# Kernel optimization log

Measured on AMD Instinct MI355X. Metric: run time of the kernel, lower is better.

Reference implementation:

```python
"""Hybrid decoder residual block (Griffin-style gated parallel mixers).

Inputs:  x (BATCH, SEQ, D_MODEL) float32 plus per-layer parameters (leading DEPTH axis).
Output:  (BATCH, SEQ, D_MODEL) float32.

Per layer:
  h  = RMSNorm(x)
  p  = h @ w_in  -> columns split into [SWA q | SWA k | SWA v | MLA q-latent | MLA kv-latent | MLA rope-key | gate_swa | gate_mla]
  A  = sliding-window GQA (window 128) with learned per-head sinks, rotary on full head dim, banded 128-blocks
  B  = multi-head latent attention (low-rank q / kv, decoupled rotary key), causal, swept in 128-query blocks
  y  = sigmoid(gate_swa) * (A @ w_o_swa) + sigmoid(gate_mla) * (B @ w_o_mla)
  x  = x + y @ w_out
  x  = x + SwiGLU(RMSNorm(x))
final RMSNorm.
"""
import jax, jax.numpy as jnp
from jax import lax
import numpy as np

D_MODEL = 1024
BATCH = 8
SEQ = 4096
DEPTH = 1

EPS = 1e-6
ROPE_THETA = 10000.0
BLOCK = 128

HEAD_DIM = 64
SWA_HEADS = 8
SWA_KV_HEADS = 2
SWA_GROUP = SWA_HEADS // SWA_KV_HEADS
WINDOW = 128

MLA_HEADS = 8
MLA_NOPE_DIM = 64
MLA_ROPE_DIM = 32
MLA_V_DIM = 64
MLA_QK_DIM = MLA_NOPE_DIM + MLA_ROPE_DIM
Q_LORA_RANK = 384
KV_LORA_RANK = 256

D_FF = -(-8 * D_MODEL // (3 * 256)) * 256

IN_SIZES = [
    SWA_HEADS * HEAD_DIM,
    SWA_KV_HEADS * HEAD_DIM,
    SWA_KV_HEADS * HEAD_DIM,
    Q_LORA_RANK,
    KV_LORA_RANK,
    MLA_ROPE_DIM,
    D_MODEL,
    D_MODEL,
]
IN_WIDTH = int(sum(IN_SIZES))
IN_OFFSETS = [int(v) for v in np.cumsum(IN_SIZES)[:-1]]


def rmsnorm(x, g):
    xf = x.astype(jnp.float32)
    xf = xf * lax.rsqrt(jnp.mean(xf * xf, axis=-1, keepdims=True) + EPS)
    return (xf * g.astype(jnp.float32)).astype(x.dtype)


def rope_tables(seq, dim):
    inv = ROPE_THETA ** (-jnp.arange(0, dim, 2, dtype=jnp.float32) / dim)
    ang = jnp.arange(seq, dtype=jnp.float32)[:, None] * inv[None, :]
    return jnp.cos(ang)[:, None, :], jnp.sin(ang)[:, None, :]


def apply_rope(x, cos, sin):
    xf = x.astype(jnp.float32)
    x1, x2 = jnp.split(xf, 2, axis=-1)
    out = jnp.concatenate([x1 * cos - x2 * sin, x2 * cos + x1 * sin], axis=-1)
    return out.astype(x.dtype)


def swa_sink_attention(q, k, v, sinks):
    B, S = q.shape[0], q.shape[1]
    nb = S // BLOCK
    qb = q.reshape(B, nb, BLOCK, SWA_KV_HEADS, SWA_GROUP, HEAD_DIM)

    def band(t):
        tp = jnp.pad(t, ((0, 0), (BLOCK, 0), (0, 0), (0, 0)))
        tb = tp.reshape(B, nb + 1, BLOCK, SWA_KV_HEADS, HEAD_DIM)
        return jnp.concatenate([tb[:, :-1], tb[:, 1:]], axis=2)

    kw, vw = band(k), band(v)
    s = jnp.einsum('bnqhgd,bnkhd->bnhgqk', qb, kw,
                   preferred_element_type=jnp.float32) * (HEAD_DIM ** -0.5)
    qi = jnp.arange(BLOCK)[:, None]
    kj = jnp.arange(2 * BLOCK)[None, :]
    diff = qi - kj + BLOCK
    band_ok = (diff >= 0) & (diff < WINDOW)
    kpos = jnp.arange(nb)[:, None] * BLOCK + kj - BLOCK
    mask = band_ok[None] & (kpos >= 0)[:, None, :]
    s = jnp.where(mask[None, :, None, None], s, -jnp.inf)
    sink = sinks.astype(jnp.float32).reshape(1, 1, SWA_KV_HEADS, SWA_GROUP, 1, 1)
    m = jnp.maximum(jnp.max(s, axis=-1, keepdims=True), sink)
    p = jnp.exp(s - m)
    denom = jnp.sum(p, axis=-1, keepdims=True) + jnp.exp(sink - m)
    p = (p / denom).astype(v.dtype)
    o = jnp.einsum('bnhgqk,bnkhd->bnqhgd', p, vw)
    return o.reshape(B, S, SWA_HEADS * HEAD_DIM)


def mla_attention(q_nope, q_rope, k_nope, k_rope, v):
    B, S = q_nope.shape[0], q_nope.shape[1]
    nb = S // BLOCK
    scale = MLA_QK_DIM ** -0.5
    kpos = jnp.arange(S)

    def to_blocks(t):
        return jnp.moveaxis(t.reshape(B, nb, BLOCK, *t.shape[2:]), 1, 0)

    def one_block(args):
        qn, qr, n = args
        s = (jnp.einsum('bqhd,bkhd->bhqk', qn, k_nope, preferred_element_type=jnp.float32)
             + jnp.einsum('bqhr,bkr->bhqk', qr, k_rope, preferred_element_type=jnp.float32)) * scale
        qpos = n * BLOCK + jnp.arange(BLOCK)
        causal = kpos[None, :] <= qpos[:, None]
        s = jnp.where(causal[None, None], s, -jnp.inf)
        p = jax.nn.softmax(s, axis=-1).astype(v.dtype)
        return jnp.einsum('bhqk,bkhd->bqhd', p, v)

    o = lax.map(one_block, (to_blocks(q_nope), to_blocks(q_rope), jnp.arange(nb)))
    return jnp.moveaxis(o, 0, 1).reshape(B, S, MLA_HEADS * MLA_V_DIM)


def setup_inputs(seed: int = 0) -> dict:
    key = jax.random.key(seed)
    ks = jax.random.split(key, 17)
    f32 = jnp.float32

    def w(k, shape, fan_in):
        return jax.random.normal(k, shape, f32) * (fan_in ** -0.5)

    def gain(k, shape):
        return 1.0 + 0.02 * jax.random.normal(k, shape, f32)

    L = DEPTH
    return {
        "x": jax.random.normal(ks[0], (BATCH, SEQ, D_MODEL), f32),
        "mix_norm_g": gain(ks[1], (L, D_MODEL)),
        "w_in": w(ks[2], (L, D_MODEL, IN_WIDTH), D_MODEL),
        "swa_sinks": 0.5 * jax.random.normal(ks[3], (L, SWA_HEADS), f32),
        "q_norm_g": gain(ks[4], (L, Q_LORA_RANK)),
        "w_uq": w(ks[5], (L, Q_LORA_RANK, MLA_HEADS * MLA_QK_DIM), Q_LORA_RANK),
        "kv_norm_g": gain(ks[6], (L, KV_LORA_RANK)),
        "w_ukv": w(ks[7], (L, KV_LORA_RANK, MLA_HEADS * (MLA_NOPE_DIM + MLA_V_DIM)), KV_LORA_RANK),
        "w_o_swa": w(ks[8], (L, SWA_HEADS * HEAD_DIM, D_MODEL), SWA_HEADS * HEAD_DIM),
        "w_o_mla": w(ks[9], (L, MLA_HEADS * MLA_V_DIM, D_MODEL), MLA_HEADS * MLA_V_DIM),
        "w_out": w(ks[10], (L, D_MODEL, D_MODEL), D_MODEL),
        "ffn_norm_g": gain(ks[11], (L, D_MODEL)),
        "w_gate": w(ks[12], (L, D_MODEL, D_FF), D_MODEL),
        "w_up": w(ks[13], (L, D_MODEL, D_FF), D_MODEL),
        "w_down": w(ks[14], (L, D_FF, D_MODEL), D_FF),
        "final_norm_g": gain(ks[15], (D_MODEL,)),
    }


def reference(x, mix_norm_g, w_in, swa_sinks, q_norm_g, w_uq, kv_norm_g, w_ukv,
              w_o_swa, w_o_mla, w_out, ffn_norm_g, w_gate, w_up, w_down, final_norm_g):
    B, S = x.shape[0], x.shape[1]
    cos_a, sin_a = rope_tables(S, HEAD_DIM)
    cos_b, sin_b = rope_tables(S, MLA_ROPE_DIM)

    for l in range(DEPTH):
        h = rmsnorm(x, mix_norm_g[l])
        proj = h @ w_in[l]
        qa, ka, va, q_lat, kv_lat, k_r, g_a, g_b = jnp.split(proj, IN_OFFSETS, axis=-1)

        qa = apply_rope(qa.reshape(B, S, SWA_HEADS, HEAD_DIM), cos_a, sin_a)
        ka = apply_rope(ka.reshape(B, S, SWA_KV_HEADS, HEAD_DIM), cos_a, sin_a)
        va = va.reshape(B, S, SWA_KV_HEADS, HEAD_DIM)
        o_a = swa_sink_attention(qa, ka, va, swa_sinks[l])

        cq = rmsnorm(q_lat, q_norm_g[l])
        qb = (cq @ w_uq[l]).reshape(B, S, MLA_HEADS, MLA_QK_DIM)
        q_nope, q_rope = jnp.split(qb, [MLA_NOPE_DIM], axis=-1)
        q_rope = apply_rope(q_rope, cos_b, sin_b)
        ckv = rmsnorm(kv_lat, kv_norm_g[l])
        kvb = (ckv @ w_ukv[l]).reshape(B, S, MLA_HEADS, MLA_NOPE_DIM + MLA_V_DIM)
        k_nope, vb = jnp.split(kvb, [MLA_NOPE_DIM], axis=-1)
        k_rope = apply_rope(k_r[:, :, None, :], cos_b, sin_b)[:, :, 0, :]
        o_b = mla_attention(q_nope, q_rope, k_nope, k_rope, vb)

        y = jax.nn.sigmoid(g_a) * (o_a @ w_o_swa[l]) + jax.nn.sigmoid(g_b) * (o_b @ w_o_mla[l])
        x = x + y @ w_out[l]

        h = rmsnorm(x, ffn_norm_g[l])
        x = x + (jax.nn.silu(h @ w_gate[l]) * (h @ w_up[l])) @ w_down[l]

    return rmsnorm(x, final_norm_g)
```

## Files before the change

### kernel.hip

```cpp
#include <hip/hip_runtime.h>
#include <hip/hip_cooperative_groups.h>
#include <cstdio>
#include <cstdint>
namespace cg = cooperative_groups;

#ifndef REP_P0
#define REP_P0 1
#endif
#ifndef REP_P1
#define REP_P1 1
#endif
#ifndef REP_P2
#define REP_P2 1
#endif
#ifndef REP_MLA
#define REP_MLA 1
#endif
#ifndef REP_SWA
#define REP_SWA 1
#endif
#ifndef REP_P7
#define REP_P7 1
#endif
#ifndef REP_P8
#define REP_P8 1
#endif
#ifndef REP_BAR
#define REP_BAR 1
#endif
#ifndef REP_P4
#define REP_P4 1
#endif
#ifndef REP_P5
#define REP_P5 1
#endif
#ifndef REP_P6
#define REP_P6 1
#endif
#ifndef MK_N_LAUNCHES
#define MK_N_LAUNCHES 1
#endif

#define LAS __attribute__((address_space(3)))
#define GAS __attribute__((address_space(1)))
typedef unsigned short bf16_t;
typedef short bf16x8 __attribute__((ext_vector_type(8)));
typedef short s16x4 __attribute__((ext_vector_type(4)));
typedef float f32x2 __attribute__((ext_vector_type(2)));
typedef float f32x4 __attribute__((ext_vector_type(4)));
typedef float f32x16 __attribute__((ext_vector_type(16)));
typedef unsigned u32x2 __attribute__((ext_vector_type(2)));
typedef unsigned u32x4 __attribute__((ext_vector_type(4)));
typedef __bf16 bf16x2_t __attribute__((ext_vector_type(2)));

constexpr int NB = 8, SEQ = 4096, T = NB * SEQ, DM = 1024, DFF = 2816;
constexpr int INW = 3488, NV1 = 3584;
constexpr int O_QA = 0, O_KA = 512, O_VA = 640, O_QL = 768, O_KVL = 1152, O_KR = 1408, O_GA = 1440, O_GB = 2464;
constexpr float EPS = 1e-6f;
constexpr float LOG2E = 1.4426950408889634f;
constexpr float QA_SCALE = 0.125f * LOG2E;
constexpr float QM_SCALE = 0.10206207261596577f * LOG2E;

constexpr size_t MiB = 1u << 20;
constexpr size_t WS_W1T = 0 * MiB, WS_WUQT = 7 * MiB, WS_WUKVT = 8 * MiB, WS_WOT = 9 * MiB, WS_WOUTT = 11 * MiB, WS_WGUT = 13 * MiB, WS_WDT = 24 * MiB;
constexpr size_t WS_TAB = 30 * MiB;
constexpr size_t WS_SSQ = 32 * MiB;
constexpr size_t WS_XN = 38 * MiB;
constexpr size_t WS_SG = 102 * MiB;
constexpr size_t WS_QA = 230 * MiB;
constexpr size_t WS_KA = 262 * MiB, WS_VA = 270 * MiB;
constexpr size_t WS_QLAT = 278 * MiB, WS_KVLAT = 302 * MiB;
constexpr size_t WS_QM = 318 * MiB, WS_KM = 366 * MiB;
constexpr size_t WS_VM = 414 * MiB, WS_OB = 446 * MiB;
constexpr size_t WS_CTL = 478 * MiB, CTL_BYTES = 16384;
constexpr size_t WS_OA = 479 * MiB;
constexpr size_t WS_END = 511 * MiB;
constexpr size_t WS_Y = WS_QM;
constexpr size_t WS_X2 = WS_QLAT;
constexpr size_t WS_HDN = WS_SG;
static_assert(WS_HDN + (size_t)T * DFF * 2 <= WS_QLAT && WS_Y + (size_t)T * DM * 2 <= WS_VM, "overlays");

constexpr int NWAVES = 8;
constexpr int RING_BYTES = 131072, MISC_OFF = RING_BYTES + 320, LDS_BYTES = 147456;

__device__ __forceinline__ unsigned cvtpk(float lo, float hi) { f32x2 v = {lo, hi}; bf16x2_t b = __builtin_convertvector(v, bf16x2_t); return __builtin_bit_cast(unsigned, b); }
__device__ __forceinline__ u32x4 pack8(f32x4 a, f32x4 b) { u32x4 w; w.x = cvtpk(a[0], a[1]); w.y = cvtpk(a[2], a[3]); w.z = cvtpk(b[0], b[1]); w.w = cvtpk(b[2], b[3]); return w; }
__device__ __forceinline__ u32x2 pack4(f32x4 a) { u32x2 w; w.x = cvtpk(a[0], a[1]); w.y = cvtpk(a[2], a[3]); return w; }
__device__ __forceinline__ float bf_lo(unsigned w) { return __uint_as_float(w << 16); }
__device__ __forceinline__ float bf_hi(unsigned w) { return __uint_as_float(w & 0xffff0000u); }
__device__ __forceinline__ float sigmoidf_fast(float x) { return __builtin_amdgcn_rcpf(1.0f + __builtin_amdgcn_exp2f(-x * LOG2E)); }
__device__ __forceinline__ float wave_sum(float v) {
#pragma unroll
    for (int o = 1; o < 64; o <<= 1) v += __shfl_xor(v, o);
    return v;
}
__device__ __forceinline__ float sumsq4(f32x4 a) { return (a[0] * a[0] + a[1] * a[1]) + (a[2] * a[2] + a[3] * a[3]); }

namespace pg8 {
constexpr int BM = 256, BK = 64, HALF = 128, HTB = HALF * BK * 2, STAGE_BYTES = 8 * HTB, NXCD = 8, WGM = 8;
__host__ __device__ __forceinline__ int lds_byte(int r, int c) { const int st = (r >> 4) * 2 + (c >> 5), rr = r & 15, cc = c & 31, ob = rr * 64 + cc * 2; return st * 1024 + (ob ^ (((ob >> 9) & 1) << 5)); }
__host__ __device__ __forceinline__ void stage_rc(int b, int& R, int& C) { const int st = b / 1024, sb = b % 1024, swz = sb ^ (((sb >> 9) & 1) << 5); R = (st >> 1) * 16 + swz / 64; C = (st & 1) * 32 + (swz % 64) / 2; }
__host__ __device__ __forceinline__ int perm32(int rho) { const int n = rho >> 4, i = rho & 15; return 8 * (i >> 2) + 4 * n + (i & 3); }

struct Unit { int pm, pn, part; };
struct Gemm { const bf16_t* A; const bf16_t* Bt; int lda, ldb, K; size_t tstepA; };

struct TileOrder {
    int nM, nN, nwg, G, c;
    __device__ void init(int nM_, int nN_, int G_, int c_) { nM = nM_; nN = nN_; nwg = nM * nN; G = G_; c = c_; }
    __device__ bool tile(int i, int& pm, int& pn) const {
        const long L = (long)i * G + c; if (L >= nwg) return false;
        int wgid = (int)L; { const int q = nwg / NXCD, r = nwg % NXCD, xcd = wgid % NXCD, off = wgid / NXCD; wgid = (xcd < r ? xcd * (q + 1) : r * (q + 1) + (xcd - r) * q) + off; }
        const int nig = WGM * nN, gid = wgid / nig, fm = gid * WGM, gsz = (nM - fm) < WGM ? (nM - fm) : WGM;
        pm = fm + ((wgid % nig) % gsz); pn = (wgid % nig) / gsz; return true;
    }
};
struct SchedPlain {
    TileOrder o; const Gemm g;
    __device__ bool next(int i, Unit& u) const { u.part = 0; return o.tile(i, u.pm, u.pn); }
    __device__ __forceinline__ void ptrs(const Unit& u, const char*& a, const char*& b) const { a = (const char*)g.A + (size_t)u.pm * g.tstepA; b = (const char*)g.Bt + (size_t)u.pn * BM * g.ldb * 2; }
    __device__ __forceinline__ bool keep(const Unit&) const { return false; }
};
struct SchedPair {
    TileOrder o; const bf16_t* A0; const bf16_t* A1; const bf16_t* Bt; int lda, ldb, K;
    __device__ bool next(int i, Unit& u) const { u.part = i & 1; return o.tile(i >> 1, u.pm, u.pn); }
    __device__ __forceinline__ void ptrs(const Unit& u, const char*& a, const char*& b) const { a = (const char*)(u.part ? A1 : A0) + (size_t)u.pm * BM * lda * 2; b = (const char*)Bt + (size_t)u.pn * BM * ldb * 2 + (size_t)u.part * K * 2; }
    __device__ __forceinline__ bool keep(const Unit& u) const { return u.part == 0; }
};

template <class Epi, class Sched, bool ALIGN_EPI, bool SP2>
__device__ __forceinline__ void gemm_phase(LAS unsigned char* lds, const int lda, const int ldb, const int K, const Sched& S, const Epi& E, const int kstepA_ = BK * 2) {
    const int tid = threadIdx.x, wid = __builtin_amdgcn_readfirstlane(tid >> 6), lane = tid & 63, wr = wid >> 2, wc = wid & 3, fr = lane & 15, fq = lane >> 4;
    const int nt = K / BK;
    unsigned voffA[2], voffB[2];
#pragma unroll
    for (int i = 0; i < 2; ++i) { int R, C; stage_rc(tid * 16 + i * 8192, R, C); const int Rb = (R & ~31) + perm32(R & 31);
        voffA[i] = (unsigned)(R * lda + C) * 2u; voffB[i] = (unsigned)(Rb * ldb + C) * 2u; }
    const size_t kstep = (size_t)(BK * 2), kstepA = (size_t)kstepA_;
    const size_t hstepA = (size_t)HALF * lda * 2, hstepB = (size_t)HALF * ldb * 2;
    const unsigned ldsw = (unsigned)wid * 1024u;
    const int aoff = lds_byte(wr * 64 + fr, fq * 8), boff = lds_byte(wc * 32 + fr, fq * 8);
#define PG8_SA(b, h) (((b) * 2 + (h)) * HTB)
#define PG8_SB(b, h) ((4 + (b) * 2 + (h)) * HTB)
#define PG8_STAGE(bufoff, gbase, voff) do { _Pragma("unroll") for (int _i = 0; _i < 2; ++_i) \
        __builtin_amdgcn_global_load_lds((const unsigned*)((const char*)(gbase) + (voff)[_i]), (LAS unsigned*)(lds + (bufoff) + ldsw + _i * 8192), 16, 0, 0); } while (0)
#define PG8_LDA(dst, b, h) do { _Pragma("unroll") for (int m = 0; m < 4; ++m) _Pragma("unroll") for (int k = 0; k < 2; ++k) dst[m][k] = *(const LAS bf16x8*)(lds + PG8_SA(b, h) + aoff + m * 2048 + k * 1024); } while (0)
#define PG8_LDB(dst, b, h) do { _Pragma("unroll") for (int n = 0; n < 2; ++n) _Pragma("unroll") for (int k = 0; k < 2; ++k) dst[n][k] = *(const LAS bf16x8*)(lds + PG8_SB(b, h) + boff + n * 2048 + k * 1024); } while (0)
#define PG8_MMA(ai, bj, At, Bt) do { __builtin_amdgcn_s_setprio(1); _Pragma("unroll") for (int m = 0; m < 4; ++m) _Pragma("unroll") for (int n = 0; n < 2; ++n) _Pragma("unroll") for (int k = 0; k < 2; ++k) \
        acc[ai][bj][m][n] = __builtin_amdgcn_mfma_f32_16x16x32_bf16(Bt[n][k], At[m][k], acc[ai][bj][m][n], 0, 0, 0); __builtin_amdgcn_s_setprio(0); } while (0)
#define PG8_WAIT_V(n) asm volatile("s_waitcnt vmcnt(" #n ")" ::: "memory")
#define PG8_WAIT_L(n) asm volatile("s_waitcnt lgkmcnt(" #n ")" ::: "memory")
#define PG8_BAR __builtin_amdgcn_s_barrier()
#define PG8_SCHED __builtin_amdgcn_sched_barrier(0)
    Unit cur, nxt; int ui = 0;
    if (!S.next(0, cur)) return;
    f32x4 acc[2][2][4][2];
#pragma unroll
    for (int a = 0; a < 2; ++a)
#pragma unroll
        for (int b = 0; b < 2; ++b)
#pragma unroll
            for (int m = 0; m < 4; ++m)
#pragma unroll
                for (int n = 0; n < 2; ++n) acc[a][b][m][n] = (f32x4){0.f, 0.f, 0.f, 0.f};
    bf16x8 At[4][2], B0[2][2], B1[2][2];
    const char* cA; const char* cB; S.ptrs(cur, cA, cB);
    if constexpr (SP2) {
        PG8_STAGE(PG8_SB(0, 0), cB, voffB); PG8_STAGE(PG8_SB(0, 1), cB + hstepB, voffB); PG8_STAGE(PG8_SA(0, 0), cA, voffA); PG8_STAGE(PG8_SA(0, 1), cA + hstepA, voffA);
        if (wr == 1) PG8_BAR;
        PG8_WAIT_V(2); PG8_BAR;
        PG8_STAGE(PG8_SB(1, 0), cB + kstep, voffB); PG8_STAGE(PG8_SA(1, 0), cA + kstepA, voffA); PG8_STAGE(PG8_SB(1, 1), cB + hstepB + kstep, voffB);
        PG8_WAIT_V(6); PG8_BAR;
    } else {
        PG8_STAGE(PG8_SB(0, 0), cB, voffB); PG8_STAGE(PG8_SA(0, 0), cA, voffA); PG8_STAGE(PG8_SB(0, 1), cB + hstepB, voffB); PG8_STAGE(PG8_SA(0, 1), cA + hstepA, voffA);
        if (wr == 1) PG8_BAR;
        PG8_WAIT_V(4); PG8_BAR;
        PG8_STAGE(PG8_SB(1, 0), cB + kstep, voffB); PG8_STAGE(PG8_SA(1, 0), cA + kstepA, voffA); PG8_STAGE(PG8_SB(1, 1), cB + hstepB + kstep, voffB);
        PG8_WAIT_V(6); PG8_BAR;
    }
    for (;;) {
        const bool has_next = S.next(ui + 1, nxt);
        const char* nA = cA; const char* nB = cB; if (has_next) S.ptrs(nxt, nA, nB);
#pragma unroll 1
        for (int t = 0; t < nt; t += 2) {
            const bool last = (t == nt - 2);
            const char* a1 = cA + (size_t)(t + 1) * kstepA;
            const char* a2 = last ? nA : cA + (size_t)(t + 2) * kstepA; const char* b2 = last ? nB : cB + (size_t)(t + 2) * kstep;
            const char* a3 = a2 + kstepA; const char* b3 = b2 + kstep;
            if constexpr (SP2) {
            PG8_LDB(B0, 0, 0); PG8_LDB(B1, 0, 1); PG8_SCHED; PG8_LDA(At, 0, 0); PG8_STAGE(PG8_SA(1, 1), a1 + hstepA, voffA);
            PG8_WAIT_V(8); PG8_WAIT_L(0); PG8_BAR; PG8_MMA(0, 0, At, B0); PG8_MMA(0, 1, At, B1); PG8_BAR; PG8_SCHED;
            PG8_LDA(At, 0, 1); PG8_STAGE(PG8_SB(0, 0), b2, voffB); PG8_STAGE(PG8_SB(0, 1), b2 + hstepB, voffB); PG8_STAGE(PG8_SA(0, 0), a2, voffA);
            PG8_WAIT_V(8); PG8_WAIT_L(0); PG8_BAR; PG8_MMA(1, 0, At, B0); PG8_MMA(1, 1, At, B1); PG8_BAR; PG8_SCHED;
            PG8_LDB(B0, 1, 0); PG8_LDB(B1, 1, 1); PG8_SCHED; PG8_LDA(At, 1, 0); PG8_STAGE(PG8_SA(0, 1), a2 + hstepA, voffA);
            PG8_WAIT_V(8); PG8_WAIT_L(0); PG8_BAR; PG8_MMA(0, 0, At, B0); PG8_MMA(0, 1, At, B1); PG8_BAR; PG8_SCHED;
            PG8_LDA(At, 1, 1); PG8_STAGE(PG8_SB(1, 0), b3, voffB); PG8_STAGE(PG8_SB(1, 1), b3 + hstepB, voffB); PG8_STAGE(PG8_SA(1, 0), a3, voffA);
            PG8_WAIT_V(8); PG8_WAIT_L(0); PG8_BAR; PG8_MMA(1, 0, At, B0); PG8_MMA(1, 1, At, B1); PG8_BAR; PG8_SCHED;
            } else {
            PG8_LDB(B0, 0, 0); PG8_SCHED; PG8_LDA(At, 0, 0); PG8_STAGE(PG8_SA(1, 1), a1 + hstepA, voffA);
            PG8_WAIT_L(8); PG8_BAR; PG8_WAIT_L(0); PG8_MMA(0, 0, At, B0); PG8_BAR; PG8_SCHED;
            PG8_LDB(B1, 0, 1); PG8_STAGE(PG8_SB(0, 0), b2, voffB);
            PG8_BAR; PG8_WAIT_L(0); PG8_MMA(0, 1, At, B1); PG8_BAR;
// ... 116 lines not shown
                }
        }
    }
};

struct EpiUQ {
    bf16_t* QM; const float* SSQ_Q; const float *cosB, *sinB;
    __device__ __forceinline__ void operator()(f32x4 (&acc)[2][2][4][2], const Unit& u, int wr, int wc, int fr, int fq) const {
        const int pn = u.pn, rbase = u.pm * 256 + wr * 64 + fr;
#pragma unroll
        for (int ai = 0; ai < 2; ++ai)
#pragma unroll
            for (int m = 0; m < 4; ++m) {
                const int r = rbase + ai * 128 + m * 16, pos = r & (SEQ - 1);
                const f32x4 sa = *(const f32x4*)(SSQ_Q + (size_t)r * 8), sb = *(const f32x4*)(SSQ_Q + (size_t)r * 8 + 4);
                const float ss = ((sa[0] + sa[1]) + (sa[2] + sa[3])) + ((sb[0] + sb[1]) + (sb[2] + sb[3]));
                const float rs = __builtin_amdgcn_rsqf(ss * (1.0f / 384.0f) + EPS) * QM_SCALE;
                if (pn < 2) {
#pragma unroll
                    for (int bj = 0; bj < 2; ++bj)
                        *(u32x4*)(QM + (size_t)r * 768 + (4 * pn + 2 * bj + (wc >> 1)) * 96 + 32 * (wc & 1) + 8 * fq) = pack8(acc[ai][bj][m][0] * rs, acc[ai][bj][m][1] * rs);
                } else {
                    const int i0 = 4 * fq;
                    const f32x4 c4 = *(const f32x4*)(cosB + pos * 16 + i0), s4 = *(const f32x4*)(sinB + pos * 16 + i0);
#pragma unroll
                    for (int bj = 0; bj < 2; ++bj) {
                        const f32x4 x1 = acc[ai][bj][m][0] * rs, x2 = acc[ai][bj][m][1] * rs;
                        bf16_t* dst = QM + (size_t)r * 768 + (4 * bj + wc) * 96 + 64 + i0;
                        *(u32x2*)dst = pack4(x1 * c4 - x2 * s4); *(u32x2*)(dst + 16) = pack4(x2 * c4 + x1 * s4);
                    }
                }
                asm volatile("" ::: "memory");
            }
    }
};
struct EpiUKV {
    bf16_t *KM, *VM; const float* SSQ_KV;
    __device__ __forceinline__ void operator()(f32x4 (&acc)[2][2][4][2], const Unit& u, int wr, int wc, int fr, int fq) const {
        const int pn = u.pn, rbase = u.pm * 256 + wr * 64 + fr;
#pragma unroll
        for (int ai = 0; ai < 2; ++ai)
#pragma unroll
            for (int m = 0; m < 4; ++m) {
                const int r = rbase + ai * 128 + m * 16;
                const f32x4 sa = *(const f32x4*)(SSQ_KV + (size_t)r * 4);
                const float rs = __builtin_amdgcn_rsqf(((sa[0] + sa[1]) + (sa[2] + sa[3])) * (1.0f / 256.0f) + EPS);
#pragma unroll
                for (int bj = 0; bj < 2; ++bj) {
                    const int h = 4 * (pn & 1) + 2 * bj + (wc >> 1), d = 32 * (wc & 1) + 8 * fq;
                    bf16_t* dst = (pn < 2) ? KM + (size_t)r * 768 + h * 96 + d : VM + (size_t)r * 512 + h * 64 + d;
                    *(u32x4*)dst = pack8(acc[ai][bj][m][0] * rs, acc[ai][bj][m][1] * rs);
                }
                asm volatile("" ::: "memory");
            }
    }
};
struct EpiGate {
    const bf16_t* SG; bf16_t* Y;
    __device__ __forceinline__ void operator()(f32x4 (&acc)[2][2][4][2], const Unit& u, int wr, int wc, int fr, int fq) const {
        const int rbase = u.pm * 256 + wr * 64 + fr, cb = u.pn * 256 + 32 * wc + 8 * fq;
#pragma unroll
        for (int ai = 0; ai < 2; ++ai)
#pragma unroll
            for (int m = 0; m < 4; ++m) {
                const int r = rbase + ai * 128 + m * 16;
#pragma unroll
                for (int bj = 0; bj < 2; ++bj) {
                    const int c = cb + 128 * bj;
                    const u32x4 wb = *(const u32x4*)(SG + (size_t)r * 2048 + 1024 + c);
                    f32x4 b0 = {bf_lo(wb.x), bf_hi(wb.x), bf_lo(wb.y), bf_hi(wb.y)}, b1 = {bf_lo(wb.z), bf_hi(wb.z), bf_lo(wb.w), bf_hi(wb.w)};
                    if (u.part == 0) {
                        const u32x4 wa = *(const u32x4*)(SG + (size_t)r * 2048 + c);
                        const f32x4 a0 = {bf_lo(wa.x), bf_hi(wa.x), bf_lo(wa.y), bf_hi(wa.y)}, a1 = {bf_lo(wa.z), bf_hi(wa.z), bf_lo(wa.w), bf_hi(wa.w)};
#pragma unroll
                        for (int e = 0; e < 4; ++e) { acc[ai][bj][m][0][e] *= a0[e] * __builtin_amdgcn_rcpf(b0[e]); acc[ai][bj][m][1][e] *= a1[e] * __builtin_amdgcn_rcpf(b1[e]); }
                    } else {
                        *(u32x4*)(Y + (size_t)r * 1024 + c) = pack8(acc[ai][bj][m][0] * b0, acc[ai][bj][m][1] * b1);
                    }
                }
            }
    }
};
struct EpiRes1 {
    const float* X; float* OUT; bf16_t* X1B; float* SSQ;
    __device__ __forceinline__ void operator()(f32x4 (&acc)[2][2][4][2], const Unit& u, int wr, int wc, int fr, int fq) const {
        const int rbase = u.pm * 256 + wr * 64 + fr, cb = u.pn * 256 + 32 * wc + 8 * fq;
#pragma unroll
        for (int ai = 0; ai < 2; ++ai)
#pragma unroll
            for (int m = 0; m < 4; ++m) {
                const int r = rbase + ai * 128 + m * 16; float q = 0.f;
#pragma unroll
                for (int bj = 0; bj < 2; ++bj) {
                    const size_t o = (size_t)r * 1024 + cb + 128 * bj;
                    const f32x4 v0 = *(const f32x4*)(X + o) + acc[ai][bj][m][0], v1 = *(const f32x4*)(X + o + 4) + acc[ai][bj][m][1];
                    *(f32x4*)(OUT + o) = v0; *(f32x4*)(OUT + o + 4) = v1; *(u32x4*)(X1B + o) = pack8(v0, v1);
                    q += sumsq4(v0) + sumsq4(v1);
                }
                q += __shfl_xor(q, 16); q += __shfl_xor(q, 32);
                if (fq == 0) SSQ[(size_t)r * 16 + 4 * u.pn + wc] = q;
            }
    }
};
struct EpiSwiglu {
    const float* SSQ; bf16_t* HDN;
    __device__ __forceinline__ void operator()(f32x4 (&acc)[2][2][4][2], const Unit& u, int wr, int wc, int fr, int fq) const {
        const int rbase = u.pm * 256 + wr * 64 + fr, cb = u.pn * 128 + 32 * wc + 8 * fq;
#pragma unroll
        for (int ai = 0; ai < 2; ++ai)
#pragma unroll
            for (int m = 0; m < 4; ++m) {
                const int r = rbase + ai * 128 + m * 16;
                float ss = 0.f;
#pragma unroll
                for (int i = 0; i < 4; ++i) { const f32x4 s4 = *(const f32x4*)(SSQ + (size_t)r * 16 + 4 * i); ss += (s4[0] + s4[1]) + (s4[2] + s4[3]); }
                const float rs = __builtin_amdgcn_rsqf(ss * (1.0f / 1024.0f) + EPS);
                f32x4 h0, h1;
#pragma unroll
                for (int e = 0; e < 4; ++e) {
                    const float g0 = acc[ai][0][m][0][e] * rs, g1 = acc[ai][0][m][1][e] * rs;
                    h0[e] = g0 * sigmoidf_fast(g0) * (acc[ai][1][m][0][e] * rs); h1[e] = g1 * sigmoidf_fast(g1) * (acc[ai][1][m][1][e] * rs);
                }
                *(u32x4*)(HDN + (((size_t)u.pm * (DFF / 64) + (cb >> 6)) * 256 + (r & 255)) * 64 + (cb & 63)) = pack8(h0, h1);
            }
    }
};
struct EpiRes2 {
    const float* X1; float* OUT; float* SSQ;
    __device__ __forceinline__ void operator()(f32x4 (&acc)[2][2][4][2], const Unit& u, int wr, int wc, int fr, int fq) const {
        const int rbase = u.pm * 256 + wr * 64 + fr, cb = u.pn * 256 + 32 * wc + 8 * fq;
#pragma unroll
        for (int ai = 0; ai < 2; ++ai)
#pragma unroll
            for (int m = 0; m < 4; ++m) {
                const int r = rbase + ai * 128 + m * 16; float q = 0.f;
#pragma unroll
                for (int bj = 0; bj < 2; ++bj) {
                    const size_t o = (size_t)r * 1024 + cb + 128 * bj;
                    const f32x4 v0 = *(const f32x4*)(X1 + o) + acc[ai][bj][m][0], v1 = *(const f32x4*)(X1 + o + 4) + acc[ai][bj][m][1];
                    *(f32x4*)(OUT + o) = v0; *(f32x4*)(OUT + o + 4) = v1;
                    q += sumsq4(v0) + sumsq4(v1);
                }
                q += __shfl_xor(q, 16); q += __shfl_xor(q, 32);
                if (fq == 0) SSQ[(size_t)r * 16 + 4 * u.pn + wc] = q;
            }
    }
};

namespace att {
constexpr int KSLOT = 12288, VSLOT = 8192, NKSL = 2, NVSL = 3;
constexpr int LDS_K = 0, LDS_V = NKSL * KSLOT, LDS_WS = LDS_V + NVSL * VSLOT, LDS_OST = LDS_WS + NWAVES * 256, LDS_TOTAL = LDS_OST + NWAVES * 4096;
static_assert(LDS_TOTAL <= RING_BYTES, "attention LDS");
constexpr float THR = 6.0f;
__device__ __forceinline__ int crow(int r, int hi) { return (r & 3) + 8 * (r >> 2) + 4 * hi; }
__device__ __forceinline__ void glds16(const void* g, unsigned lds_base) {
    unsigned sv; asm volatile("s_mov_b32 %0, m0\n\ts_mov_b32 m0, %2\n\ts_nop 0\n\tglobal_load_lds_dwordx4 %1, off\n\ts_mov_b32 m0, %0" : "=&s"(sv) : "v"(g), "s"(lds_base) : "memory"); }
#define ATT_WAIT_BAR() asm volatile("s_waitcnt vmcnt(0) lgkmcnt(0)\n\ts_barrier" ::: "memory")
#define MX3(a, b, c) __builtin_fmaxf(__builtin_fmaxf((a), (b)), (c))
__device__ __forceinline__ float rowmax(const f32x16& p0, const f32x16& p1) {
    float a = MX3(p0[0], p0[1], p1[0]), b = MX3(p0[2], p0[3], p1[1]); a = MX3(a, p1[2], p1[3]);
#pragma unroll
    for (int r = 4; r < 16; r += 4) { a = MX3(a, p0[r], p0[r + 1]); b = MX3(b, p0[r + 2], p0[r + 3]); a = MX3(a, p1[r], p1[r + 1]); b = MX3(b, p1[r + 2], p1[r + 3]); }
    float m = __builtin_fmaxf(a, b); auto rr = __builtin_amdgcn_permlane32_swap(__float_as_uint(m), __float_as_uint(m), false, false);
    return __builtin_fmaxf(__uint_as_float(rr[0]), __uint_as_float(rr[1])); }
typedef short v4i16_t __attribute__((ext_vector_type(4)));
__device__ __forceinline__ s16x4 vtr(const LAS char* p) { return __builtin_bit_cast(s16x4, __builtin_amdgcn_ds_read_tr16_b64_v4i16((LAS v4i16_t*)p)); }

template <int DQK, bool SWA>
__device__ __forceinline__ void unit(const bf16_t* Qw, int qpitch, const bf16_t* Kb, int kpitch, const bf16_t* Vb, int vpitch, bf16_t* Ow, int opitch,
                                     int pos0, int t0, int t1, int band_from, float m_init, float l_init, LAS unsigned char* lds) {
    constexpr int NKS = DQK / 16, NCH = DQK / 8;
    constexpr bool FIRST_REF = !SWA;
    const int tid = threadIdx.x, lane = tid & 63, r32 = lane & 31, hi = lane >> 5; const int wid = __builtin_amdgcn_readfirstlane(tid >> 6);
#ifndef ATT_LATE
#define ATT_LATE (wid >= 4)
#endif
    const bool late = ATT_LATE;
    const unsigned lds0 = (unsigned)(uintptr_t)lds;
    LAS float* wsf = (LAS float*)(lds + LDS_WS) + wid * 64;
    const bf16_t* ksrc = Kb + (size_t)lane * kpitch + wid * 8;
    const bf16_t* vsrc = Vb + (size_t)(16 * (wid & 3) + (lane >> 2)) * vpitch + (wid >> 2) * 32 + (lane & 3) * 8;
    const unsigned kdst = lds0 + LDS_K + wid * 1024, vdst = lds0 + LDS_V + wid * 1024;
#define ATT_DMA(t, ks, vs) do { glds16(ksrc + (size_t)(t) * 64 * kpitch, (unsigned)__builtin_amdgcn_readfirstlane(kdst + (ks) * KSLOT)); \
        if (NCH > 8 && wid + 8 < NCH) glds16(ksrc + (size_t)(t) * 64 * kpitch + 64, (unsigned)__builtin_amdgcn_readfirstlane(kdst + (ks) * KSLOT + 8192)); \
        glds16(vsrc + (size_t)(t) * 64 * vpitch, (unsigned)__builtin_amdgcn_readfirstlane(vdst + (vs) * VSLOT)); } while (0)
    ATT_DMA(t0, 0, 0);
    bf16x8 qr[NKS];
#pragma unroll
    for (int d0 = 0; d0 < NKS; ++d0) qr[d0] = *(const bf16x8*)(Qw + (size_t)r32 * qpitch + d0 * 16 + hi * 8);
    float mrun = FIRST_REF ? 0.f : m_init, l_reg = (hi == 0) ? l_init : 0.f; f32x16 o[2]; o[0] = f32x16{}; o[1] = f32x16{};
    f32x16 negm;
#pragma unroll
    for (int r = 0; r < 16; ++r) negm[r] = -mrun;
    asm volatile("" : "+v"(negm));
    const int qpos = pos0 + r32;
    f32x16 p0, p1;
    const LAS char* vlane = (const LAS char*)(lds + LDS_V) + ((lane >> 4) & 1) * 32 + (lane & 3) * 8 + (4 * hi + ((lane & 15) >> 2)) * 64;
    const LAS unsigned char* klane = lds + LDS_K + hi * 1024 + r32 * 16;

#define ATT_QK(ks) do { const LAS unsigned char* kb_ = klane + (ks) * KSLOT; bf16x8 kf[2 * NKS]; \
        _Pragma("unroll") for (int d0 = 0; d0 < NKS; ++d0) { kf[2 * d0] = *(const LAS bf16x8*)(kb_ + d0 * 2048); kf[2 * d0 + 1] = *(const LAS bf16x8*)(kb_ + d0 * 2048 + 512); } \
        __builtin_amdgcn_sched_barrier(0); \
        _Pragma("unroll") for (int d0 = 0; d0 < NKS; ++d0) { \
            if (d0 == 0) { p0 = __builtin_amdgcn_mfma_f32_32x32x16_bf16(kf[0], qr[0], negm, 0, 0, 0); p1 = __builtin_amdgcn_mfma_f32_32x32x16_bf16(kf[1], qr[0], negm, 0, 0, 0); } \
            else { p0 = __builtin_amdgcn_mfma_f32_32x32x16_bf16(kf[2 * d0], qr[d0], p0, 0, 0, 0); p1 = __builtin_amdgcn_mfma_f32_32x32x16_bf16(kf[2 * d0 + 1], qr[d0], p1, 0, 0, 0); } } } while (0)
#define ATT_SMPV(tt, vs) do { \
        const LAS char* vp = vlane + (vs) * VSLOT; s16x4 vlo[8], vhh[8]; \
        _Pragma("unroll") for (int i_ = 0; i_ < 8; ++i_) { vlo[i_] = vtr(vp + (i_ >> 2) * 4096 + (i_ & 3) * 1024); vhh[i_] = vtr(vp + (i_ >> 2) * 4096 + (i_ & 3) * 1024 + 512); } \
        __builtin_amdgcn_sched_barrier(0); \
        if (SWA || (tt) >= band_from) { const int kb0 = (tt) * 64 + 4 * hi; \
            _Pragma("unroll") for (int r = 0; r < 16; ++r) { const int kv = kb0 + (r & 3) + 8 * (r >> 2); \
                bool ok0 = kv <= qpos, ok1 = kv + 32 <= qpos; if (SWA) { ok0 = ok0 && (kv > qpos - 128); ok1 = ok1 && (kv + 32 > qpos - 128); } \
                if (!ok0) p0[r] = -__builtin_inff(); if (!ok1) p1[r] = -__builtin_inff(); } } \
        const float rm = rowmax(p0, p1); \
        const bool first_ = FIRST_REF && (tt) == t0; \
        if (first_ || __any(rm > THR)) { \
            const float dl = first_ ? rm : __builtin_fmaxf(rm, 0.f); mrun += dl; \
            _Pragma("unroll") for (int r = 0; r < 16; ++r) { p0[r] -= dl; p1[r] -= dl; } \
            _Pragma("unroll") for (int r = 0; r < 16; ++r) negm[r] = -mrun; \
            asm volatile("" : "+v"(negm)); \
            if (!first_) { const float f = __builtin_amdgcn_exp2f(-dl); l_reg *= f; if (hi == 0) wsf[r32] = f; \
                _Pragma("unroll") for (int r = 0; r < 16; ++r) { const float fr_ = wsf[crow(r, hi)]; o[0][r] *= fr_; o[1][r] *= fr_; } } } \
// ... 133 lines not shown
    for (int j = 0; j < 4; ++j) { const int n = (lane >> 3) + 8 * j; const LAS float* s = scr + (8 * c) * 33 + n;
        u32x4 o; o.x = cvtpk(s[0 * 33], s[1 * 33]); o.y = cvtpk(s[2 * 33], s[3 * 33]); o.z = cvtpk(s[4 * 33], s[5 * 33]); o.w = cvtpk(s[6 * 33], s[7 * 33]);
        *(u32x4*)(dst + (size_t)n * ldd + k0 + 8 * c) = o; }
    asm volatile("s_waitcnt lgkmcnt(0)" ::: "memory");
}

__device__ __forceinline__ void tr_item(const float* W, int ldw, int sc, const float* gain, int k0, bf16_t* dst, int ldd, LAS float* scr, int lane) {
    if (gain) tr_item_t<true>(W, ldw, sc, gain, k0, dst, ldd, scr, lane); else tr_item_t<false>(W, ldw, sc, gain, k0, dst, ldd, scr, lane);
}

__global__ void __launch_bounds__(NWAVES * 64, 2) fwd_kernel(Args args) {
    extern __shared__ __attribute__((aligned(16))) unsigned char lds_raw[];
    LAS unsigned char* lds = (LAS unsigned char*)lds_raw;
    const int tid = threadIdx.x, lane = tid & 63, wave = __builtin_amdgcn_readfirstlane(tid >> 6);
    const int G = gridDim.x, bx = blockIdx.x;
    const int vcu = (G % 8 == 0) ? (bx % 8) * (G / 8) + bx / 8 : bx;
    unsigned char* ws = args.ws;
    const float* X = args.in[0]; float* OUT = args.out;
    bf16_t* W1T = (bf16_t*)(ws + WS_W1T); bf16_t* WUQT = (bf16_t*)(ws + WS_WUQT); bf16_t* WUKVT = (bf16_t*)(ws + WS_WUKVT); bf16_t* WOT = (bf16_t*)(ws + WS_WOT);
    bf16_t* WOUTT = (bf16_t*)(ws + WS_WOUTT); bf16_t* WGUT = (bf16_t*)(ws + WS_WGUT); bf16_t* WDT = (bf16_t*)(ws + WS_WDT);
    float* cosA = (float*)(ws + WS_TAB); float* sinA = cosA + SEQ * 32; float* cosB = sinA + SEQ * 32; float* sinB = cosB + SEQ * 16;
    float* SSQ_Q = (float*)(ws + WS_SSQ); float* SSQ_KV = SSQ_Q + (size_t)T * 8; float* SSQ_X1 = SSQ_KV + (size_t)T * 4; float* SSQ_X2 = SSQ_X1 + (size_t)T * 16;
    bf16_t* XN = (bf16_t*)(ws + WS_XN); bf16_t* SG = (bf16_t*)(ws + WS_SG); bf16_t* QA = (bf16_t*)(ws + WS_QA); bf16_t* KA = (bf16_t*)(ws + WS_KA); bf16_t* VA = (bf16_t*)(ws + WS_VA);
    bf16_t* QLAT = (bf16_t*)(ws + WS_QLAT); bf16_t* KVLAT = (bf16_t*)(ws + WS_KVLAT); bf16_t* QM = (bf16_t*)(ws + WS_QM); bf16_t* KM = (bf16_t*)(ws + WS_KM);
    bf16_t* VM = (bf16_t*)(ws + WS_VM); bf16_t* OB = (bf16_t*)(ws + WS_OB); bf16_t* OA = (bf16_t*)(ws + WS_OA); bf16_t* Y = (bf16_t*)(ws + WS_Y); bf16_t* HDN = (bf16_t*)(ws + WS_HDN); float* X2 = (float*)(ws + WS_X2);
    const int lo = args.ph_lo, hi = args.ph_hi;
#ifndef PHASE_MASK
#define PHASE_MASK 0x1ff
#endif
#define IN(k) (((PHASE_MASK >> (k)) & 1) && lo <= (k) && (k) < hi)
#if MK_N_LAUNCHES == 1
    for (int u = tid; u < 32; u += NWAVES * 64) ((LAS unsigned*)(lds + MISC_OFF))[u] = 0u;
    __syncthreads();
    const XcdBarrier bar = xcd_barrier_post((unsigned*)(ws + WS_CTL), (volatile LAS unsigned*)(lds + MISC_OFF) + 8);
#define GRID_BAR() do { for (int rb_ = 0; rb_ < REP_BAR; ++rb_) xcd_barrier(bar); } while (0)
#else
#define GRID_BAR() do {} while (0)
#endif

    if (IN(0)) {
      for (int rep_ = 0; rep_ < REP_P0; ++rep_) {
        LAS float* scr = (LAS float*)(lds + wave * 16384);
        const int gw = vcu * NWAVES + wave, NGW = G * NWAVES;
        constexpr int I_W1 = (DM / 64) * (NV1 / 32), I_UQ = (384 / 64) * (768 / 32), I_UKV = (256 / 64) * (1024 / 32), I_O = (512 / 64) * (1024 / 32), I_OUT = (DM / 64) * (DM / 32),
                      I_GU = (DM / 64) * (2 * DFF / 32), I_D = (DFF / 64) * (DM / 32);
        constexpr int NITEMS = I_W1 + I_UQ + I_UKV + 2 * I_O + I_OUT + I_GU + I_D;
        const int ln = lane & 31;
        for (int it = gw; it < NITEMS; it += NGW) {
            int r = it;
            if (r < I_W1) { const int nblk = NV1 / 32, kb = r / nblk, nb = r % nblk; tr_item(args.in[2], INW, src_w1(nb * 32 + ln), nullptr, kb * 64, W1T + (size_t)nb * 32 * DM, DM, scr, lane); continue; } r -= I_W1;
            if (r < I_UQ) { const int nblk = 768 / 32, kb = r / nblk, nb = r % nblk; tr_item(args.in[5], 768, src_uq(nb * 32 + ln), args.in[4], kb * 64, WUQT + (size_t)nb * 32 * 384, 384, scr, lane); continue; } r -= I_UQ;
            if (r < I_UKV) { const int nblk = 1024 / 32, kb = r / nblk, nb = r % nblk; tr_item(args.in[7], 1024, src_ukv(nb * 32 + ln), args.in[6], kb * 64, WUKVT + (size_t)nb * 32 * 256, 256, scr, lane); continue; } r -= I_UKV;
            if (r < I_O) { const int nblk = 1024 / 32, kb = r / nblk, nb = r % nblk; tr_item(args.in[8], DM, nb * 32 + ln, nullptr, kb * 64, WOT + (size_t)nb * 32 * 1024, 1024, scr, lane); continue; } r -= I_O;
            if (r < I_O) { const int nblk = 1024 / 32, kb = r / nblk, nb = r % nblk; tr_item(args.in[9], DM, nb * 32 + ln, nullptr, kb * 64, WOT + (size_t)nb * 32 * 1024 + 512, 1024, scr, lane); continue; } r -= I_O;
            if (r < I_OUT) { const int nblk = DM / 32, kb = r / nblk, nb = r % nblk; tr_item(args.in[10], DM, nb * 32 + ln, nullptr, kb * 64, WOUTT + (size_t)nb * 32 * DM, DM, scr, lane); continue; } r -= I_OUT;
            if (r < I_GU) { const int nblk = 2 * DFF / 32, kb = r / nblk, nb = r % nblk; const int v = nb * 32, pn = v >> 8, bj = (v >> 7) & 1, c = 128 * pn + (v & 127) + ln;
                            tr_item(bj ? args.in[13] : args.in[12], DFF, c, args.in[11], kb * 64, WGUT + (size_t)v * DM, DM, scr, lane); continue; } r -= I_GU;
            { const int nblk = DM / 32, kb = r / nblk, nb = r % nblk; tr_item(args.in[14], DM, nb * 32 + ln, nullptr, kb * 64, WDT + (size_t)nb * 32 * DFF, DFF, scr, lane); }
        }
        for (int i = (vcu * NWAVES + wave) * 64 + lane; i < SEQ * 32; i += G * NWAVES * 64) {
            { const int p = i >> 5, j = i & 31; const double a = (double)p * pow(10000.0, -(double)j / 32.0); cosA[i] = (float)cos(a); sinA[i] = (float)sin(a); }
            if (i < SEQ * 16) { const int p = i >> 4, j = i & 15; const double a = (double)p * pow(10000.0, -(double)j / 16.0); cosB[i] = (float)cos(a); sinB[i] = (float)sin(a); }
        }
        const float* g1 = args.in[1];
        f32x4 gv[4];
#pragma unroll
        for (int j = 0; j < 4; ++j) gv[j] = *(const f32x4*)(g1 + 4 * lane + 256 * j);
        for (int m = gw; m < T; m += NGW) {
            const f32x4* xr = (const f32x4*)(X + (size_t)m * DM) + lane;
            f32x4 v[4]; float s = 0.f;
#pragma unroll
            for (int j = 0; j < 4; ++j) { v[j] = xr[64 * j]; s += sumsq4(v[j]); }
            const float rs = 1.0f / sqrtf(wave_sum(s) * (1.0f / DM) + EPS);
            u32x2* o8 = (u32x2*)(XN + (size_t)m * DM) + lane;
#pragma unroll
            for (int j = 0; j < 4; ++j) o8[64 * j] = pack4(v[j] * rs * gv[j]);
        }
      }
        if (IN(1)) GRID_BAR();
    }

    if (IN(1)) {
        pg8::Gemm g{XN, W1T, DM, DM, DM, (size_t)256 * DM * 2};
        pg8::SchedPlain S{{}, g}; S.o.init(T / 256, NV1 / 256, G, bx);
        EpiProj E{QA, KA, VA, QLAT, KVLAT, KM, SG, SSQ_Q, SSQ_KV, cosA, sinA, cosB, sinB};
        pg8::gemm_phase<EpiProj, pg8::SchedPlain, true, true>(lds, DM, DM, DM, S, E);
        if (REP_P1 > 1) pg8::gemm_phase<EpiProj, pg8::SchedPlain, true, true>(lds, DM, DM, DM, S, E);
        if (IN(2)) GRID_BAR();
    }

    if (IN(2)) {
        { pg8::Gemm g{QLAT, WUQT, 384, 384, 384, (size_t)256 * 384 * 2};
          pg8::SchedPlain S{{}, g}; S.o.init(T / 256, 3, G, bx);
          EpiUQ E{QM, SSQ_Q, cosB, sinB};
          pg8::gemm_phase<EpiUQ, pg8::SchedPlain, true, true>(lds, 384, 384, 384, S, E);
          if (REP_P2 > 1) pg8::gemm_phase<EpiUQ, pg8::SchedPlain, true, true>(lds, 384, 384, 384, S, E); }
        { pg8::Gemm g{KVLAT, WUKVT, 256, 256, 256, (size_t)256 * 256 * 2};
          pg8::SchedPlain S{{}, g}; S.o.init(T / 256, 4, G, (G - 1) - bx);
          EpiUKV E{KM, VM, SSQ_KV};
          pg8::gemm_phase<EpiUKV, pg8::SchedPlain, true, true>(lds, 256, 256, 256, S, E);
          if (REP_P2 > 1) pg8::gemm_phase<EpiUKV, pg8::SchedPlain, true, true>(lds, 256, 256, 256, S, E); }
        if (IN(3)) GRID_BAR();
    }

    if (IN(3)) {
        const float* sinks = args.in[3];
        for (int rep_ = 0; rep_ < REP_MLA; ++rep_)
        for (int base = vcu; base < 256; base += G) {
            const int bh = base >> 2, s = base & 3, b = bh >> 3, h = bh & 7;
            for (int i = 0; i < 4; ++i) {
                const int qb = (i == 0) ? s : (i == 1) ? 7 - s : (i == 2) ? 8 + s : 15 - s;
                const size_t row0 = (size_t)b * SEQ;
                const int q0 = qb * 256 + wave * 32;
                att::unit<96, false>(QM + (row0 + q0) * 768 + h * 96, 768, KM + row0 * 768 + h * 96, 768, VM + row0 * 512 + h * 64, 512,
                                     OB + (row0 + q0) * 512 + h * 64, 512, q0, 0, 4 * qb + 4, 4 * qb, -1e30f, 0.f, lds);
            }
        }
        for (int rep_ = 0; rep_ < REP_SWA; ++rep_)
        for (int base = vcu; base < 256; base += G) {
            const int bk = base >> 4, b = bk >> 1, kvh = bk & 1;
            for (int i = 0; i < 4; ++i) {
                const int blk = (base & 15) + 16 * i;
                const size_t row0 = (size_t)b * SEQ;
                const int hq = 4 * kvh + (wave >> 1), q0 = 64 * blk + 32 * (wave & 1);
                const int t0 = blk >= 2 ? blk - 2 : 0;
                const float sk = sinks[hq] * LOG2E;
                att::unit<64, true>(QA + (row0 + q0) * 512 + hq * 64, 512, KA + row0 * 128 + kvh * 64, 128, VA + row0 * 128 + kvh * 64, 128,
                                    OA + (row0 + q0) * 512 + hq * 64, 512, q0, t0, blk + 1, 0, sk, 1.0f, lds);
            }
        }
        if (IN(4)) GRID_BAR();
    }

    if (IN(4)) {
        pg8::SchedPair S{{}, OA, OB, WOT, 512, 1024, 512}; S.o.init(T / 256, 4, G, bx);
        EpiGate E{SG, Y};
        for (int rep_ = 0; rep_ < REP_P4; ++rep_) pg8::gemm_phase<EpiGate, pg8::SchedPair, true, true>(lds, 512, 1024, 512, S, E);
        if (IN(5)) GRID_BAR();
    }

    if (IN(5)) {
        pg8::Gemm g{Y, WOUTT, DM, DM, DM, (size_t)256 * DM * 2};
        pg8::SchedPlain S{{}, g}; S.o.init(T / 256, 4, G, bx);
        EpiRes1 E{X, OUT, XN, SSQ_X1};
        for (int rep_ = 0; rep_ < REP_P5; ++rep_) pg8::gemm_phase<EpiRes1, pg8::SchedPlain, true, true>(lds, DM, DM, DM, S, E);
        if (IN(6)) GRID_BAR();
    }

    if (IN(6)) {
        pg8::Gemm g{XN, WGUT, DM, DM, DM, (size_t)256 * DM * 2};
        pg8::SchedPlain S{{}, g}; S.o.init(T / 256, 22, G, bx);
        EpiSwiglu E{SSQ_X1, HDN};
        for (int rep_ = 0; rep_ < REP_P6; ++rep_) pg8::gemm_phase<EpiSwiglu, pg8::SchedPlain, true, true>(lds, DM, DM, DM, S, E);
        if (IN(7)) GRID_BAR();
    }

    if (IN(7)) {
        pg8::Gemm g{HDN, WDT, 64, DFF, DFF, (size_t)(DFF / 64) * 256 * 64 * 2};
        pg8::SchedPlain S{{}, g}; S.o.init(T / 256, 4, G, bx);
        EpiRes2 E{OUT, X2, SSQ_X2};
        pg8::gemm_phase<EpiRes2, pg8::SchedPlain, true, true>(lds, 64, DFF, DFF, S, E, 256 * 64 * 2);
        if (REP_P7 > 1) pg8::gemm_phase<EpiRes2, pg8::SchedPlain, true, true>(lds, 64, DFF, DFF, S, E, 256 * 64 * 2);
        if (IN(8)) GRID_BAR();
    }

    if (IN(8)) {
        const int gw = vcu * NWAVES + wave, NGW = G * NWAVES;
        const float* gf = args.in[15];
        f32x4 gv[4];
#pragma unroll
        for (int j = 0; j < 4; ++j) gv[j] = *(const f32x4*)(gf + 4 * lane + 256 * j);
        for (int rep_ = 0; rep_ < REP_P8; ++rep_)
        for (int m = gw; m < T; m += NGW) {
            float ss = 0.f;
#pragma unroll
            for (int i = 0; i < 4; ++i) { const f32x4 s4 = *(const f32x4*)(SSQ_X2 + (size_t)m * 16 + 4 * i); ss += (s4[0] + s4[1]) + (s4[2] + s4[3]); }
            const float rs = 1.0f / sqrtf(ss * (1.0f / DM) + EPS);
            const f32x4* xr = (const f32x4*)(X2 + (size_t)m * DM) + lane; f32x4* orow = (f32x4*)(OUT + (size_t)m * DM) + lane;
#pragma unroll
            for (int j = 0; j < 4; ++j) orow[64 * j] = xr[64 * j] * rs * gv[j];
        }
    }
#undef IN
#undef GRID_BAR
}

extern "C" void kernel_launch(void* const* d_in, const int* in_sizes, int n_in, void* d_out, int out_size, void* d_ws, size_t ws_size, hipStream_t stream) {
    static int grid = 0;
    if (grid == 0) {
        if (n_in != 16 || out_size != T * DM || ws_size < WS_END) { fprintf(stderr, "kernel_launch: unexpected shapes (n_in %d out %d ws %zu, need ws >= %zu)\n", n_in, out_size, ws_size, (size_t)WS_END); grid = -1; return; }
        int dev = 0, cus = 0, per_cu = 0;
        hipGetDevice(&dev); hipDeviceGetAttribute(&cus, hipDeviceAttributeMultiprocessorCount, dev);
        if (hipFuncSetAttribute((const void*)fwd_kernel, hipFuncAttributeMaxDynamicSharedMemorySize, LDS_BYTES) != hipSuccess) { fprintf(stderr, "kernel_launch: hipFuncSetAttribute failed\n"); grid = -1; return; }
        if (hipOccupancyMaxActiveBlocksPerMultiprocessor(&per_cu, (const void*)fwd_kernel, NWAVES * 64, LDS_BYTES) != hipSuccess || per_cu < 1) { fprintf(stderr, "kernel_launch: occupancy query says %d\n", per_cu); per_cu = 1; }
        (void)hipGetLastError();
        grid = cus;
        fprintf(stderr, "kernel_launch: grid %d (cus %d, per_cu %d)\n", grid, cus, per_cu);
    }
    if (grid < 0) return;
    Args a{};
    for (int i = 0; i < 16; ++i) a.in[i] = (const float*)d_in[i];
    a.out = (float*)d_out; a.ws = (unsigned char*)d_ws;
#if MK_N_LAUNCHES == 1
    a.ph_lo = 0; a.ph_hi = 9;
    if (hipMemsetAsync((char*)d_ws + WS_CTL, 0, CTL_BYTES, stream) != hipSuccess) { fprintf(stderr, "kernel_launch: memset failed\n"); return; }
    void* kargs[] = {&a};
    hipError_t e = hipLaunchCooperativeKernel((const void*)fwd_kernel, dim3(grid), dim3(NWAVES * 64), kargs, LDS_BYTES, stream);
    if (e != hipSuccess) fprintf(stderr, "cooperative launch failed: %s (grid %d)\n", hipGetErrorString(e), grid);
#else
    for (int p = 0; p < 9; ++p) { a.ph_lo = p; a.ph_hi = p + 1; hipLaunchKernelGGL(fwd_kernel, dim3(grid), dim3(NWAVES * 64), LDS_BYTES, stream, a); }
#endif
}
```

Measured before the change: 1.384 ms.

## Drop fp32 residual store, reuse bf16 residual, reverse down-proj tile order

```diff
diff --git a/kernel.hip b/kernel.hip
--- a/kernel.hip
+++ b/kernel.hip
@@ -27,6 +27,9 @@
 #endif
 #ifndef REP_BAR
 #define REP_BAR 1
+#endif
+#ifndef P7_REV
+#define P7_REV 2
 #endif
 #ifndef REP_P4
 #define REP_P4 1
@@ -116,8 +119,8 @@
     }
 };
 struct SchedPlain {
-    TileOrder o; const Gemm g;
-    __device__ bool next(int i, Unit& u) const { u.part = 0; return o.tile(i, u.pm, u.pn); }
+    TileOrder o; const Gemm g; int rev;
+    __device__ bool next(int i, Unit& u) const { u.part = 0; if (rev > 0) { if (i >= rev) return false; return o.tile(rev - 1 - i, u.pm, u.pn); } return o.tile(i, u.pm, u.pn); }
     __device__ __forceinline__ void ptrs(const Unit& u, const char*& a, const char*& b) const { a = (const char*)g.A + (size_t)u.pm * g.tstepA; b = (const char*)g.Bt + (size_t)u.pn * BM * g.ldb * 2; }
     __device__ __forceinline__ bool keep(const Unit&) const { return false; }
 };
@@ -400,7 +403,7 @@
     }
 };
 struct EpiRes1 {
-    const float* X; float* OUT; bf16_t* X1B; float* SSQ;
+    const float* X; bf16_t* X1B; float* SSQ;
     __device__ __forceinline__ void operator()(f32x4 (&acc)[2][2][4][2], const Unit& u, int wr, int wc, int fr, int fq) const {
         const int rbase = u.pm * 256 + wr * 64 + fr, cb = u.pn * 256 + 32 * wc + 8 * fq;
 #pragma unroll
@@ -412,7 +415,7 @@
                 for (int bj = 0; bj < 2; ++bj) {
                     const size_t o = (size_t)r * 1024 + cb + 128 * bj;
                     const f32x4 v0 = *(const f32x4*)(X + o) + acc[ai][bj][m][0], v1 = *(const f32x4*)(X + o + 4) + acc[ai][bj][m][1];
-                    *(f32x4*)(OUT + o) = v0; *(f32x4*)(OUT + o + 4) = v1; *(u32x4*)(X1B + o) = pack8(v0, v1);
+                    *(u32x4*)(X1B + o) = pack8(v0, v1);
                     q += sumsq4(v0) + sumsq4(v1);
                 }
                 q += __shfl_xor(q, 16); q += __shfl_xor(q, 32);
@@ -444,7 +447,7 @@
     }
 };
 struct EpiRes2 {
-    const float* X1; float* OUT; float* SSQ;
+    const bf16_t* X1B; float* OUT; float* SSQ;
     __device__ __forceinline__ void operator()(f32x4 (&acc)[2][2][4][2], const Unit& u, int wr, int wc, int fr, int fq) const {
         const int rbase = u.pm * 256 + wr * 64 + fr, cb = u.pn * 256 + 32 * wc + 8 * fq;
 #pragma unroll
@@ -455,7 +458,8 @@
 #pragma unroll
                 for (int bj = 0; bj < 2; ++bj) {
                     const size_t o = (size_t)r * 1024 + cb + 128 * bj;
-                    const f32x4 v0 = *(const f32x4*)(X1 + o) + acc[ai][bj][m][0], v1 = *(const f32x4*)(X1 + o + 4) + acc[ai][bj][m][1];
+                    const u32x4 xb = *(const u32x4*)(X1B + o);
+                    const f32x4 v0 = (f32x4){bf_lo(xb.x), bf_hi(xb.x), bf_lo(xb.y), bf_hi(xb.y)} + acc[ai][bj][m][0], v1 = (f32x4){bf_lo(xb.z), bf_hi(xb.z), bf_lo(xb.w), bf_hi(xb.w)} + acc[ai][bj][m][1];
                     *(f32x4*)(OUT + o) = v0; *(f32x4*)(OUT + o + 4) = v1;
                     q += sumsq4(v0) + sumsq4(v1);
                 }
@@ -755,7 +759,7 @@
 
     if (IN(1)) {
         pg8::Gemm g{XN, W1T, DM, DM, DM, (size_t)256 * DM * 2};
-        pg8::SchedPlain S{{}, g}; S.o.init(T / 256, NV1 / 256, G, bx);
+        pg8::SchedPlain S{{}, g, 0}; S.o.init(T / 256, NV1 / 256, G, bx);
         EpiProj E{QA, KA, VA, QLAT, KVLAT, KM, SG, SSQ_Q, SSQ_KV, cosA, sinA, cosB, sinB};
         pg8::gemm_phase<EpiProj, pg8::SchedPlain, true, true>(lds, DM, DM, DM, S, E);
         if (REP_P1 > 1) pg8::gemm_phase<EpiProj, pg8::SchedPlain, true, true>(lds, DM, DM, DM, S, E);
@@ -764,12 +768,12 @@
 
     if (IN(2)) {
         { pg8::Gemm g{QLAT, WUQT, 384, 384, 384, (size_t)256 * 384 * 2};
-          pg8::SchedPlain S{{}, g}; S.o.init(T / 256, 3, G, bx);
+          pg8::SchedPlain S{{}, g, 0}; S.o.init(T / 256, 3, G, bx);
           EpiUQ E{QM, SSQ_Q, cosB, sinB};
           pg8::gemm_phase<EpiUQ, pg8::SchedPlain, true, true>(lds, 384, 384, 384, S, E);
           if (REP_P2 > 1) pg8::gemm_phase<EpiUQ, pg8::SchedPlain, true, true>(lds, 384, 384, 384, S, E); }
         { pg8::Gemm g{KVLAT, WUKVT, 256, 256, 256, (size_t)256 * 256 * 2};
-          pg8::SchedPlain S{{}, g}; S.o.init(T / 256, 4, G, (G - 1) - bx);
+          pg8::SchedPlain S{{}, g, 0}; S.o.init(T / 256, 4, G, (G - 1) - bx);
           EpiUKV E{KM, VM, SSQ_KV};
           pg8::gemm_phase<EpiUKV, pg8::SchedPlain, true, true>(lds, 256, 256, 256, S, E);
           if (REP_P2 > 1) pg8::gemm_phase<EpiUKV, pg8::SchedPlain, true, true>(lds, 256, 256, 256, S, E); }
@@ -814,15 +818,15 @@
 
     if (IN(5)) {
         pg8::Gemm g{Y, WOUTT, DM, DM, DM, (size_t)256 * DM * 2};
-        pg8::SchedPlain S{{}, g}; S.o.init(T / 256, 4, G, bx);
-        EpiRes1 E{X, OUT, XN, SSQ_X1};
+        pg8::SchedPlain S{{}, g, 0}; S.o.init(T / 256, 4, G, bx);
+        EpiRes1 E{X, XN, SSQ_X1};
         for (int rep_ = 0; rep_ < REP_P5; ++rep_) pg8::gemm_phase<EpiRes1, pg8::SchedPlain, true, true>(lds, DM, DM, DM, S, E);
         if (IN(6)) GRID_BAR();
     }
 
     if (IN(6)) {
         pg8::Gemm g{XN, WGUT, DM, DM, DM, (size_t)256 * DM * 2};
-        pg8::SchedPlain S{{}, g}; S.o.init(T / 256, 22, G, bx);
+        pg8::SchedPlain S{{}, g, 0}; S.o.init(T / 256, 22, G, bx);
         EpiSwiglu E{SSQ_X1, HDN};
         for (int rep_ = 0; rep_ < REP_P6; ++rep_) pg8::gemm_phase<EpiSwiglu, pg8::SchedPlain, true, true>(lds, DM, DM, DM, S, E);
         if (IN(7)) GRID_BAR();
@@ -830,8 +834,8 @@
 
     if (IN(7)) {
         pg8::Gemm g{HDN, WDT, 64, DFF, DFF, (size_t)(DFF / 64) * 256 * 64 * 2};
-        pg8::SchedPlain S{{}, g}; S.o.init(T / 256, 4, G, bx);
-        EpiRes2 E{OUT, X2, SSQ_X2};
+        pg8::SchedPlain S{{}, g, (G == 256) ? P7_REV : 0}; S.o.init(T / 256, 4, G, bx);
+        EpiRes2 E{XN, X2, SSQ_X2};
         pg8::gemm_phase<EpiRes2, pg8::SchedPlain, true, true>(lds, 64, DFF, DFF, S, E, 256 * 64 * 2);
         if (REP_P7 > 1) pg8::gemm_phase<EpiRes2, pg8::SchedPlain, true, true>(lds, 64, DFF, DFF, S, E, 256 * 64 * 2);
         if (IN(8)) GRID_BAR();
```

New measurement: 1.339 ms. 1.03x faster.
